# Performance work log

Measured on AMD Instinct MI355X. Metric: run time of the kernel, lower is better.

The kernel has to match this reference:

```python
import math
import jax, jax.numpy as jnp
from jax import lax
import numpy as np

D_MODEL = 1024
BATCH = 4
SEQ = 4096
DEPTH = 1

CTX_LEN = 256
GRID_W = 64
CHUNK = 64
EPS = 1e-6

GLA_HEADS = 4
GLA_DK = 64
GLA_DV = 128
GLA_INNER = GLA_HEADS * GLA_DV
GLA_RANK = 16
GLA_GATE_NORM = 16.0

SSD_HEADS = 8
SSD_P = 64
SSD_N = 64
SSD_GROUPS = 2
SSD_INNER = SSD_HEADS * SSD_P
SSD_CONV_DIM = SSD_INNER + 2 * SSD_GROUPS * SSD_N
CONV_K = 3

D_MIX = GLA_INNER + SSD_INNER
D_FF = -(-8 * D_MODEL // (3 * 256)) * 256

PROJ_SIZES = (GLA_HEADS * GLA_DK, GLA_HEADS * GLA_DK, GLA_INNER, GLA_INNER, 2 * GLA_RANK,
              SSD_INNER, SSD_CONV_DIM, 2 * SSD_HEADS)
D_IN_PROJ = sum(PROJ_SIZES)
PROJ_SPLITS = tuple(int(s) for s in np.cumsum(PROJ_SIZES)[:-1])


def rms_norm(x, g):
    xf = x.astype(jnp.float32)
    y = xf * lax.rsqrt(jnp.mean(xf * xf, axis=-1, keepdims=True) + EPS)
    return (y * g).astype(x.dtype)


def modulate(h, shift, scale):
    return h * (1 + scale[:, None]) + shift[:, None]


def _flip(*arrs):
    return tuple(a[:, ::-1] for a in arrs)


def _chunks(a):
    b, t = a.shape[:2]
    return jnp.moveaxis(a.reshape(b, t // CHUNK, CHUNK, *a.shape[2:]), 1, 0)


def _unchunk(a):
    a = jnp.moveaxis(a, 0, 1)
    return a.reshape(a.shape[0], a.shape[1] * a.shape[2], *a.shape[3:])


def _grid_dwconv(u, w, grid_hw):
    b, t, ch = u.shape
    img = u.reshape(b, grid_hw[0], grid_hw[1], ch)
    out = lax.conv_general_dilated(img, w[:, :, None, :].astype(u.dtype), (1, 1), "SAME",
                                   dimension_numbers=("NHWC", "HWIO", "NHWC"),
                                   feature_group_count=ch)
    return out.reshape(b, t, ch)


def _gla_scan(q, k, v, g, s0):
    mask = jnp.tril(jnp.ones((CHUNK, CHUNK), bool))

    def step(s, inp):
        qc, kc, vc, gc = inp
        cum = jnp.cumsum(gc.astype(jnp.float32), axis=1)
        inter = jnp.einsum("blhk,bhkv->blhv", qc * jnp.exp(cum), s)
        diff = cum[:, :, None] - cum[:, None, :]
        decay = jnp.exp(jnp.where(mask[None, :, :, None, None], diff, -jnp.inf))
        att = jnp.einsum("bihk,bjhk,bijhk->bhij", qc, kc, decay)
        intra = jnp.einsum("bhij,bjhv->bihv", att, vc)
        tot = cum[:, -1]
        s_new = s * jnp.exp(tot)[..., None] + jnp.einsum(
            "blhk,blhv->bhkv", kc * jnp.exp(tot[:, None] - cum), vc)
        return s_new, inter + intra

    s_fin, out = lax.scan(step, s0, (_chunks(q), _chunks(k), _chunks(v), _chunks(g)))
    return _unchunk(out), s_fin


def _ssd_scan(xs, dt, a, bm, cm, s0):
    mask = jnp.tril(jnp.ones((CHUNK, CHUNK), bool))

    def step(s, inp):
        xc, dtc, ac, bc, cc = inp
        cum = jnp.cumsum(ac.astype(jnp.float32), axis=1)
        seg = cum[:, :, None] - cum[:, None, :]
        lmat = jnp.exp(jnp.where(mask[None, :, :, None], seg, -jnp.inf))
        scores = jnp.einsum("bihn,bjhn,bijh->bhij", cc, bc, lmat)
        intra = jnp.einsum("bhij,bjhp->bihp", scores, xc * dtc[..., None])
        inter = jnp.einsum("bihn,bhpn->bihp", cc, s) * jnp.exp(cum)[..., None]
        tot = cum[:, -1]
        w = (jnp.exp(tot[:, None] - cum) * dtc)[..., None]
        s_new = s * jnp.exp(tot)[:, :, None, None] + jnp.einsum("blhn,blhp->bhpn", bc * w, xc)
        return s_new, inter + intra

    s_fin, out = lax.scan(step, s0, (_chunks(xs), _chunks(dt), _chunks(a), _chunks(bm), _chunks(cm)))
    return _unchunk(out), s_fin


def _bidir(scan_fn, ctx_f, ctx_b, lat_f, lat_b, s0):
    yc_f, sc_f = scan_fn(*ctx_f, s0)
    yl_f, _ = scan_fn(*lat_f, sc_f)
    yc_b, sc_b = scan_fn(*_flip(*ctx_b), s0)
    yl_b, _ = scan_fn(*_flip(*lat_b), sc_b)
    return yc_f + yc_b[:, ::-1], yl_f + yl_b[:, ::-1]


def _stream_features(h, grid_hw, w_in, conv_w, conv_b, gla_wg_f, gla_bg_f, gla_wg_b, gla_bg_b,
                     a_log_f, a_log_b, dt_bias_f, dt_bias_b):
    b, t, _ = h.shape
    q, k, v, r, lr, z, xbc, dt_raw = jnp.split(h @ w_in, PROJ_SPLITS, axis=-1)
    heads = lambda arr, n: arr.reshape(b, t, n, -1)
    lr_f, lr_b = jnp.split(lr, 2, axis=-1)
    g_f = heads(jax.nn.log_sigmoid(lr_f @ gla_wg_f + gla_bg_f) / GLA_GATE_NORM, GLA_HEADS)
    g_b = heads(jax.nn.log_sigmoid(lr_b @ gla_wg_b + gla_bg_b) / GLA_GATE_NORM, GLA_HEADS)
    xbc = jax.nn.silu(_grid_dwconv(xbc, conv_w, grid_hw) + conv_b)
    xs, bm, cm = jnp.split(xbc, [SSD_INNER, SSD_INNER + SSD_GROUPS * SSD_N], axis=-1)
    rep = SSD_HEADS // SSD_GROUPS
    dt_f_raw, dt_b_raw = jnp.split(dt_raw, 2, axis=-1)
    dt_f = jax.nn.softplus(dt_f_raw + dt_bias_f)
    dt_b = jax.nn.softplus(dt_b_raw + dt_bias_b)
    return {
        "q": heads(q, GLA_HEADS) * GLA_DK ** -0.5,
        "k": heads(k, GLA_HEADS),
        "v": heads(v, GLA_HEADS),
        "r": r, "g_f": g_f, "g_b": g_b,
        "xs": heads(xs, SSD_HEADS),
        "bm": jnp.repeat(heads(bm, SSD_GROUPS), rep, axis=2),
        "cm": jnp.repeat(heads(cm, SSD_GROUPS), rep, axis=2),
        "dt_f": dt_f, "a_f": dt_f * -jnp.exp(a_log_f),
        "dt_b": dt_b, "a_b": dt_b * -jnp.exp(a_log_b),
        "z": z,
    }


def _merge_heads(f, y_gla, y_ssd, gla_norm, d_skip, ssd_norm, w_out):
    b, t = y_gla.shape[:2]
    o_gla = rms_norm(y_gla, gla_norm) * jax.nn.silu(f["r"]).reshape(b, t, GLA_HEADS, GLA_DV)
    y = (y_ssd + d_skip[:, None] * f["xs"]).reshape(b, t, SSD_INNER) * jax.nn.silu(f["z"])
    o_ssd = rms_norm(y.reshape(b, t, SSD_GROUPS, -1), ssd_norm.reshape(SSD_GROUPS, -1))
    o = jnp.concatenate([o_gla.reshape(b, t, GLA_INNER), o_ssd.reshape(b, t, SSD_INNER)], axis=-1)
    return o @ w_out


def hybrid_mixer(h_ctx, h_lat, rows, w_in, conv_w, conv_b, gla_wg_f, gla_bg_f, gla_wg_b, gla_bg_b,
                 gla_norm, a_log_f, a_log_b, dt_bias_f, dt_bias_b, d_skip, ssd_norm, w_out):
    per_stream = (w_in, conv_w, conv_b, gla_wg_f, gla_bg_f, gla_wg_b, gla_bg_b,
                  a_log_f, a_log_b, dt_bias_f, dt_bias_b)
    fc = _stream_features(h_ctx, (1, h_ctx.shape[1]), *per_stream)
    fl = _stream_features(h_lat, (rows, GRID_W), *per_stream)
    b = h_lat.shape[0]
    gla0 = jnp.zeros((b, GLA_HEADS, GLA_DK, GLA_DV), jnp.float32)
    ssd0 = jnp.zeros((b, SSD_HEADS, SSD_P, SSD_N), jnp.float32)
    gla_in = lambda f, d: (f["q"], f["k"], f["v"], f["g_" + d])
    ssd_in = lambda f, d: (f["xs"], f["dt_" + d], f["a_" + d], f["bm"], f["cm"])
    gla_c, gla_l = _bidir(_gla_scan, gla_in(fc, "f"), gla_in(fc, "b"),
                          gla_in(fl, "f"), gla_in(fl, "b"), gla0)
    ssd_c, ssd_l = _bidir(_ssd_scan, ssd_in(fc, "f"), ssd_in(fc, "b"),
                          ssd_in(fl, "f"), ssd_in(fl, "b"), ssd0)
    y_ctx = _merge_heads(fc, gla_c, ssd_c, gla_norm, d_skip, ssd_norm, w_out)
    y_lat = _merge_heads(fl, gla_l, ssd_l, gla_norm, d_skip, ssd_norm, w_out)
    return y_ctx, y_lat


def swiglu(h, w_gate, w_up, w_down):
    return (jax.nn.silu(h @ w_gate) * (h @ w_up)) @ w_down


def setup_inputs(seed: int = 0) -> dict:
    key = jax.random.key(seed)
    ks = jax.random.split(key, 28)
    f32 = jnp.float32
    nrm = lambda k, shape, scale: jax.random.normal(k, shape, f32) * scale
    gain = lambda k, shape: 1.0 + 0.1 * jax.random.normal(k, shape, f32)

    def dt_bias(k):
        dt = jnp.exp(jax.random.uniform(k, (DEPTH, SSD_HEADS), f32, math.log(1e-3), math.log(1e-1)))
        return dt + jnp.log(-jnp.expm1(-dt))

    def a_log(k):
        return jnp.log(jax.random.uniform(k, (DEPTH, SSD_HEADS), f32, 1.0, 16.0))

    return {
        "x": nrm(ks[0], (BATCH, SEQ, D_MODEL), 1.0),
        "c": nrm(ks[1], (BATCH, D_MODEL), 1.0),
        "ctx": nrm(ks[2], (BATCH, CTX_LEN, D_MODEL), 1.0),
        "c_ctx": nrm(ks[3], (D_MODEL,), 0.5),
        "w_mod": nrm(ks[4], (DEPTH, D_MODEL, 6 * D_MODEL), D_MODEL ** -0.5),
        "b_mod": nrm(ks[5], (DEPTH, 6 * D_MODEL), 0.02),
        "norm_mix_pre": gain(ks[6], (DEPTH, D_MODEL)),
        "norm_mix_post": gain(ks[7], (DEPTH, D_MODEL)),
        "norm_ffn_pre": gain(ks[8], (DEPTH, D_MODEL)),
        "norm_ffn_post": gain(ks[9], (DEPTH, D_MODEL)),
        "w_in": nrm(ks[10], (DEPTH, D_MODEL, D_IN_PROJ), D_MODEL ** -0.5),
        "conv_w": nrm(ks[11], (DEPTH, CONV_K, CONV_K, SSD_CONV_DIM), (CONV_K * CONV_K) ** -0.5),
        "conv_b": nrm(ks[12], (DEPTH, SSD_CONV_DIM), 0.02),
        "gla_wg_f": nrm(ks[13], (DEPTH, GLA_RANK, GLA_HEADS * GLA_DK), GLA_RANK ** -0.5),
        "gla_bg_f": nrm(ks[14], (DEPTH, GLA_HEADS * GLA_DK), 0.1),
        "gla_wg_b": nrm(ks[15], (DEPTH, GLA_RANK, GLA_HEADS * GLA_DK), GLA_RANK ** -0.5),
        "gla_bg_b": nrm(ks[16], (DEPTH, GLA_HEADS * GLA_DK), 0.1),
        "gla_norm": gain(ks[17], (DEPTH, GLA_DV)),
        "a_log_f": a_log(ks[18]),
        "a_log_b": a_log(ks[19]),
        "dt_bias_f": dt_bias(ks[20]),
        "dt_bias_b": dt_bias(ks[21]),
        "d_skip": gain(ks[22], (DEPTH, SSD_HEADS)),
        "ssd_norm": gain(ks[23], (DEPTH, SSD_INNER)),
        "w_out": nrm(ks[24], (DEPTH, D_MIX, D_MODEL), D_MIX ** -0.5),
        "w_gate": nrm(ks[25], (DEPTH, D_MODEL, D_FF), D_MODEL ** -0.5),
        "w_up": nrm(ks[26], (DEPTH, D_MODEL, D_FF), D_MODEL ** -0.5),
        "w_down": nrm(ks[27], (DEPTH, D_FF, D_MODEL), D_FF ** -0.5),
    }


def reference(x, c, ctx, c_ctx, w_mod, b_mod, norm_mix_pre, norm_mix_post, norm_ffn_pre, norm_ffn_post,
              w_in, conv_w, conv_b, gla_wg_f, gla_bg_f, gla_wg_b, gla_bg_b, gla_norm,
              a_log_f, a_log_b, dt_bias_f, dt_bias_b, d_skip, ssd_norm, w_out, w_gate, w_up, w_down):
    rows = x.shape[1] // GRID_W
    x_lat, x_ctx = x, ctx
    for layer in range(DEPTH):
        m_lat = jnp.split(jax.nn.silu(c) @ w_mod[layer] + b_mod[layer], 6, axis=-1)
        m_ctx = jnp.split(jax.nn.silu(c_ctx)[None] @ w_mod[layer] + b_mod[layer], 6, axis=-1)

        h_lat = modulate(rms_norm(x_lat, norm_mix_pre[layer]), m_lat[0], m_lat[1])
        h_ctx = modulate(rms_norm(x_ctx, norm_mix_pre[layer]), m_ctx[0], m_ctx[1])
        y_ctx, y_lat = hybrid_mixer(
            h_ctx, h_lat, rows, w_in[layer], conv_w[layer], conv_b[layer],
            gla_wg_f[layer], gla_bg_f[layer], gla_wg_b[layer], gla_bg_b[layer], gla_norm[layer],
            a_log_f[layer], a_log_b[layer], dt_bias_f[layer], dt_bias_b[layer],
            d_skip[layer], ssd_norm[layer], w_out[layer])

        x_lat = x_lat + m_lat[2][:, None] * rms_norm(y_lat, norm_mix_post[layer])
        f_lat = swiglu(modulate(rms_norm(x_lat, norm_ffn_pre[layer]), m_lat[3], m_lat[4]),
                       w_gate[layer], w_up[layer], w_down[layer])
# ... rest of the reference not shown
```

## Files before the change

### kernel.hip

```cpp
#include <hip/hip_runtime.h>
#include <hip/hip_cooperative_groups.h>
#include <cstdio>
#include <cstdint>
namespace cg = cooperative_groups;
namespace pg8 {
#define PG8_LAS __attribute__((address_space(3)))
typedef unsigned short bf16_t;
typedef short bf16x8 __attribute__((ext_vector_type(8)));
typedef float f32x4 __attribute__((ext_vector_type(4)));
typedef unsigned u32x4 __attribute__((ext_vector_type(4)));
constexpr int BM = 256, BK = 64, HALF = 128, HTB = HALF * BK * 2  , STAGE_BYTES = 8 * HTB, NXCD = 8, WGM = 8;

__host__ __device__ __forceinline__ int lds_byte(int r, int c) { const int st = (r >> 4) * 2 + (c >> 5), rr = r & 15, cc = c & 31, ob = rr * 64 + cc * 2; return st * 1024 + (ob ^ (((ob >> 9) & 1) << 5)); }
__host__ __device__ __forceinline__ void stage_rc(int b, int& R, int& C) { const int st = b / 1024, sb = b % 1024, swz = sb ^ (((sb >> 9) & 1) << 5); R = (st >> 1) * 16 + swz / 64; C = (st & 1) * 32 + (swz % 64) / 2; }
__host__ __device__ __forceinline__ int perm32(int rho) { const int n = rho >> 4, i = rho & 15; return 8 * (i >> 2) + 4 * n + (i & 3); }

struct Unit { int pm, pn; };
struct Gemm { const bf16_t* A; const bf16_t* Bt; int M, N, K; };

struct StaticOrder {
    int nM, nN, nwg, G, c;
    __host__ __device__ void init(int M, int N, int G_, int c_) { nM = M / BM; nN = N / BM; nwg = nM * nN; G = G_; c = c_; }
    __host__ __device__ bool next(int i, Unit& u) const {
        const long L = (long)i * G + c; if (L >= nwg) return false;
// ... 331 lines not shown
#pragma unroll
            for (int jj = 14; jj >= 0; --jj) c[jj] += c[jj + 1];
        }
        OFFS[(d * 4 + qt) * 64 + kk] = d ? c[0] : c[15];
        { const int vcol = tid & 127, q4 = tid >> 7; const bf16* vp = PROJ + (m0 + 16 * q4) * LDP + PV + h * 128 + vcol; unsigned short vv[16];
#pragma unroll
          for (int jj = 0; jj < 16; ++jj) vv[jj] = vp[(size_t)jj * LDP];
          v4u w0, w1; w0.x = vv[0] | ((unsigned)vv[1] << 16); w0.y = vv[2] | ((unsigned)vv[3] << 16); w0.z = vv[4] | ((unsigned)vv[5] << 16); w0.w = vv[6] | ((unsigned)vv[7] << 16);
          w1.x = vv[8] | ((unsigned)vv[9] << 16); w1.y = vv[10] | ((unsigned)vv[11] << 16); w1.z = vv[12] | ((unsigned)vv[13] << 16); w1.w = vv[14] | ((unsigned)vv[15] << 16);
          *(LAS v4u*)(VT + vcol * RS + q4 * 32) = w0; *(LAS v4u*)(VT + vcol * RS + q4 * 32 + 16) = w1; }
        __syncthreads();
        float off = 0.f, tot = 0.f;
#pragma unroll
        for (int q2 = 0; q2 < 4; ++q2) { const float t = OFFS[(d * 4 + q2) * 64 + kk]; tot += t; if (d ? (q2 > qt) : (q2 < qt)) off += t; }
        if (PASS == 0) {
            unsigned pk[8];
#pragma unroll
            for (int jj = 0; jj < 16; jj += 2) pk[jj >> 1] = pk2(kv[jj] * __expf(tot - (c[jj] + off)), kv[jj + 1] * __expf(tot - (c[jj + 1] + off)));
            LAS unsigned char* KT = d ? KT1 : KT0;
            *(LAS v4u*)(KT + kk * RS + qt * 32) = (v4u){pk[0], pk[1], pk[2], pk[3]}; *(LAS v4u*)(KT + kk * RS + qt * 32 + 16) = (v4u){pk[4], pk[5], pk[6], pk[7]};
            if (qt == 0) DECG[(size_t)(ch * 2 + d) * 256 + h * 64 + kk] = __expf(tot);
        } else {
            LAS unsigned char* QE = d ? QE1 : QE0; LAS unsigned char* KE = d ? KE1 : KE0;
#pragma unroll
            for (int jj = 0; jj < 16; ++jj) { const float cu = c[jj] + off; const int tok = 16 * qt + jj;
                *(LAS unsigned short*)(QE + tok * RS + kk * 2) = (unsigned short)f2bf(qv[jj] * __expf(cu)); *(LAS unsigned short*)(KE + tok * RS + kk * 2) = (unsigned short)f2bf(kv[jj] * __expf(-cu)); }
        }
    }
    if (PASS == 0) {
        __syncthreads();
        const int d = wave & 1, kt = wave >> 1; LAS unsigned char* KT = d ? KT1 : KT0;
        const bf16x8 a0 = ldsfrag(KT, 16 * kt + lr, 0, lq), a1 = ldsfrag(KT, 16 * kt + lr, 1, lq);
        bf16* sp = STG + (size_t)((ch * 4 + h) * 2 + d) * 8192;
#pragma unroll
        for (int vt = 0; vt < 8; ++vt) { pg8::f32x4 acc = {0.f, 0.f, 0.f, 0.f};
            acc = MFMA16(a0, ldsfrag(VT, 16 * vt + lr, 0, lq), acc); acc = MFMA16(a1, ldsfrag(VT, 16 * vt + lr, 1, lq), acc);
            v2u o; o.x = pk2(acc[0], acc[1]); o.y = pk2(acc[2], acc[3]); *(v2u*)(sp + (16 * vt + lr) * 64 + 16 * kt + 4 * lq) = o; }
        __syncthreads();
    } else {
        const int it = wave & 3, vh = wave >> 2;
        bf16x8 sf[2][4][2];
#pragma unroll
        for (int d = 0; d < 2; ++d)
#pragma unroll
            for (int v4 = 0; v4 < 4; ++v4)
#pragma unroll
                for (int ks = 0; ks < 2; ++ks) sf[d][v4][ks] = *(const bf16x8*)(STG + (size_t)((ch * 4 + h) * 2 + d) * 8192 + (16 * (4 * vh + v4) + lr) * 64 + 32 * ks + 8 * lq);
        __syncthreads();
        {
            const int ait = wave >> 1;
#pragma unroll
            for (int j2 = 0; j2 < 2; ++j2) { const int jt = 2 * (wave & 1) + j2; pg8::f32x4 af = {0.f, 0.f, 0.f, 0.f}, ab = {0.f, 0.f, 0.f, 0.f};
                if (jt <= ait) { af = MFMA16(ldsfrag(KE0, 16 * jt + lr, 0, lq), ldsfrag(QE0, 16 * ait + lr, 0, lq), af); af = MFMA16(ldsfrag(KE0, 16 * jt + lr, 1, lq), ldsfrag(QE0, 16 * ait + lr, 1, lq), af); }
                if (jt >= ait) { ab = MFMA16(ldsfrag(KE1, 16 * jt + lr, 0, lq), ldsfrag(QE1, 16 * ait + lr, 0, lq), ab); ab = MFMA16(ldsfrag(KE1, 16 * jt + lr, 1, lq), ldsfrag(QE1, 16 * ait + lr, 1, lq), ab); }
                const int i = 16 * ait + lr, j0 = 16 * jt + 4 * lq; float p[4];
#pragma unroll
                for (int r = 0; r < 4; ++r) p[r] = ((j0 + r <= i) ? af[r] : 0.f) + ((j0 + r >= i) ? ab[r] : 0.f);
                v2u o; o.x = pk2(p[0], p[1]); o.y = pk2(p[2], p[3]); *(LAS v2u*)(Pm + i * RS + j0 * 2) = o; }
        }
        __syncthreads();
        pg8::f32x4 acc[4];
#pragma unroll
        for (int v4 = 0; v4 < 4; ++v4) acc[v4] = (pg8::f32x4){0.f, 0.f, 0.f, 0.f};
#pragma unroll
        for (int ks = 0; ks < 2; ++ks) { const bf16x8 bp = ldsfrag(Pm, 16 * it + lr, ks, lq), b0 = ldsfrag(QE0, 16 * it + lr, ks, lq), b1 = ldsfrag(QE1, 16 * it + lr, ks, lq);
#pragma unroll
            for (int v4 = 0; v4 < 4; ++v4) { acc[v4] = MFMA16(ldsfrag(VT, 16 * (4 * vh + v4) + lr, ks, lq), bp, acc[v4]); acc[v4] = MFMA16(sf[0][v4][ks], b0, acc[v4]); acc[v4] = MFMA16(sf[1][v4][ks], b1, acc[v4]); } }
        float ss = 0.f;
#pragma unroll
        for (int v4 = 0; v4 < 4; ++v4) ss += (acc[v4][0] * acc[v4][0] + acc[v4][1] * acc[v4][1]) + (acc[v4][2] * acc[v4][2] + acc[v4][3] * acc[v4][3]);
        ss += bperm(ss, lane ^ 16); ss += bperm(ss, lane ^ 32);
        if (lq == 0) RED[wave * 16 + lr] = ss;
        __syncthreads();
        const float rstd = rsqrtf((RED[wave * 16 + lr] + RED[(wave ^ 4) * 16 + lr]) * (1.f / 128.f) + EPS);
        const size_t m = m0 + 16 * it + lr;
#pragma unroll
        for (int v4 = 0; v4 < 4; ++v4) { const int vcol = 16 * (4 * vh + v4) + 4 * lq; const v2u rr = *(const v2u*)(PROJ + m * LDP + PR + h * 128 + vcol); const f32x4 g = *(const f32x4*)(gla_norm + vcol);
            v2u o; o.x = pk2(acc[v4][0] * rstd * g.x * silu(bflo(rr.x)), acc[v4][1] * rstd * g.y * silu(bfhi(rr.x))); o.y = pk2(acc[v4][2] * rstd * g.z * silu(bflo(rr.y)), acc[v4][3] * rstd * g.w * silu(bfhi(rr.y)));
            *(v2u*)(OMIX + m * 1024 + h * 128 + vcol) = o; }
        __syncthreads();
    }
}

template <int PASS>
__device__ __forceinline__ void ssd_unit(LAS unsigned char* lds, int ch, int g, const bf16* PROJ, const bf16* XBC, const float* At, const float* DTt, bf16* STS, float* DECS, bf16* OMIX,
                                         const float* d_skip, const float* ssd_norm) {
    int tid_o_ = threadIdx.x; asm volatile("" : "+v"(tid_o_)); const int tid = tid_o_, lane = tid & 63, wave = __builtin_amdgcn_readfirstlane(tid >> 6);
    const int lr = lane & 15, lq = lane >> 4;
    LAS unsigned char* CM = lds; LAS unsigned char* BM = lds + 9216; LAS unsigned char* BT = lds + 18432; LAS unsigned char* XT = lds + 27648;
    LAS unsigned char* Mi = lds + 64512;
    LAS float* SC = (LAS float*)(lds + 101376); LAS float* DL = (LAS float*)(lds + 101376 + 2048); LAS float* TOT = (LAS float*)(lds + 101376 + 4096); LAS float* RED = (LAS float*)(lds + 107520);
    const size_t m0 = (size_t)64 * ch;
    {
        const int d = wave >> 2, hl = wave & 3; const size_t ix = ((size_t)d * MALL + m0 + lane) * 8 + 4 * g + hl;
        float v = At[ix]; const float dt = DTt[ix];
#pragma unroll
        for (int o = 1; o < 64; o <<= 1) { const float t = bperm(v, d ? lane + o : lane - o); if (d ? (lane + o < 64) : (lane >= o)) v += t; }
        SC[wave * 64 + lane] = v; DL[wave * 64 + lane] = dt;
        if (lane == (d ? 0 : 63)) TOT[wave] = v;
    }
    if (PASS == 0) {
        { const int n = tid & 63, oct = tid >> 6; const bf16* bp = XBC + (m0 + 8 * oct) * 768 + 512 + 64 * g + n; unsigned short vv[8];
#pragma unroll
          for (int jj = 0; jj < 8; ++jj) vv[jj] = bp[(size_t)jj * 768];
          *(LAS v4u*)(BT + n * RS + oct * 16) = (v4u){vv[0] | ((unsigned)vv[1] << 16), vv[2] | ((unsigned)vv[3] << 16), vv[4] | ((unsigned)vv[5] << 16), vv[6] | ((unsigned)vv[7] << 16)}; }
        __syncthreads();
        {
            const int p = tid & 63, hl = (tid >> 6) & 3, half = tid >> 8; const bf16* xp = XBC + (m0 + 32 * half) * 768 + (4 * g + hl) * 64 + p; float xv[32];
#pragma unroll
            for (int jj = 0; jj < 32; ++jj) xv[jj] = bf1(xp[(size_t)jj * 768]);
#pragma unroll
            for (int d = 0; d < 2; ++d) { const float tot = TOT[d * 4 + hl]; const LAS float* sc = SC + (d * 4 + hl) * 64 + 32 * half; const LAS float* dl = DL + (d * 4 + hl) * 64 + 32 * half;
                LAS unsigned char* dst = XT + ((d * 4 + hl) * 64 + p) * RS + half * 64;
#pragma unroll
                for (int o8 = 0; o8 < 4; ++o8) { unsigned pk[4];
#pragma unroll
                    for (int e = 0; e < 4; ++e) { const int j0 = 8 * o8 + 2 * e; pk[e] = pk2(xv[j0] * __expf(tot - sc[j0]) * dl[j0], xv[j0 + 1] * __expf(tot - sc[j0 + 1]) * dl[j0 + 1]); }
                    *(LAS v4u*)(dst + o8 * 16) = (v4u){pk[0], pk[1], pk[2], pk[3]}; } }
            if (tid < 8) DECS[(size_t)(ch * 2 + (tid >> 2)) * 8 + 4 * g + (tid & 3)] = __expf(TOT[tid]);
        }
        __syncthreads();
        {
            const int hh = 4 * g + (wave & 3), d = wave >> 2; LAS unsigned char* XW = XT + (wave * 64) * RS; bf16* sp = STS + (size_t)((ch * 8 + hh) * 2 + d) * 4096;
#pragma unroll
            for (int nt = 0; nt < 4; ++nt) { const bf16x8 a0 = ldsfrag(BT, 16 * nt + lr, 0, lq), a1 = ldsfrag(BT, 16 * nt + lr, 1, lq);
#pragma unroll
                for (int pt = 0; pt < 4; ++pt) { pg8::f32x4 acc = {0.f, 0.f, 0.f, 0.f};
                    acc = MFMA16(a0, ldsfrag(XW, 16 * pt + lr, 0, lq), acc); acc = MFMA16(a1, ldsfrag(XW, 16 * pt + lr, 1, lq), acc);
                    v2u o; o.x = pk2(acc[0], acc[1]); o.y = pk2(acc[2], acc[3]); *(v2u*)(sp + (16 * pt + lr) * 64 + 16 * nt + 4 * lq) = o; } }
        }
        __syncthreads();
    } else {
        {
#pragma unroll
            for (int i2 = 0; i2 < 2; ++i2) { const int idx = tid + NT * i2, tok = idx >> 4, c8 = (idx & 15) * 8;
                const v4u u = *(const v4u*)(XBC + (m0 + tok) * 768 + 512 + ((c8 < 64) ? 64 * g + c8 : 128 + 64 * g + (c8 - 64)));
                *(LAS v4u*)(((c8 < 64) ? BM : CM) + tok * RS + (c8 & 63) * 2) = u; }
            const int p = tid & 63, hl = (tid >> 6) & 3, half = tid >> 8; const bf16* xp = XBC + (m0 + 32 * half) * 768 + (4 * g + hl) * 64 + p; unsigned short xv[32];
#pragma unroll
            for (int jj = 0; jj < 32; ++jj) xv[jj] = xp[(size_t)jj * 768];
            LAS unsigned char* dst = XT + (hl * 64 + p) * RS + half * 64;
#pragma unroll
            for (int o8 = 0; o8 < 4; ++o8) *(LAS v4u*)(dst + o8 * 16) = (v4u){xv[8 * o8] | ((unsigned)xv[8 * o8 + 1] << 16), xv[8 * o8 + 2] | ((unsigned)xv[8 * o8 + 3] << 16), xv[8 * o8 + 4] | ((unsigned)xv[8 * o8 + 5] << 16), xv[8 * o8 + 6] | ((unsigned)xv[8 * o8 + 7] << 16)};
        }
        const int hl = wave >> 1, ih = wave & 1, hh = 4 * g + hl;
        bf16x8 sf[2][4][2];
#pragma unroll
        for (int d = 0; d < 2; ++d)
#pragma unroll
            for (int pt = 0; pt < 4; ++pt)
#pragma unroll
                for (int ks = 0; ks < 2; ++ks) sf[d][pt][ks] = *(const bf16x8*)(STS + (size_t)((ch * 8 + hh) * 2 + d) * 4096 + (16 * pt + lr) * 64 + 32 * ks + 8 * lq);
        __syncthreads();
        {
            const int ait = wave >> 1, i = 16 * ait + lr;
#pragma unroll
            for (int j2 = 0; j2 < 2; ++j2) { const int jt = 2 * (wave & 1) + j2, j0 = 16 * jt + 4 * lq; pg8::f32x4 cb = {0.f, 0.f, 0.f, 0.f};
                cb = MFMA16(ldsfrag(BM, 16 * jt + lr, 0, lq), ldsfrag(CM, 16 * ait + lr, 0, lq), cb); cb = MFMA16(ldsfrag(BM, 16 * jt + lr, 1, lq), ldsfrag(CM, 16 * ait + lr, 1, lq), cb);
#pragma unroll
                for (int h4 = 0; h4 < 4; ++h4) { const float sfi = SC[h4 * 64 + i], sbi = SC[(4 + h4) * 64 + i]; float p[4];
#pragma unroll
                    for (int r = 0; r < 4; ++r) { const int j = j0 + r; float w = 0.f;
                        if (j <= i) w += __expf(sfi - SC[h4 * 64 + j]) * DL[h4 * 64 + j];
                        if (j >= i) w += __expf(sbi - SC[(4 + h4) * 64 + j]) * DL[(4 + h4) * 64 + j];
                        p[r] = cb[r] * w; }
                    v2u o; o.x = pk2(p[0], p[1]); o.y = pk2(p[2], p[3]); *(LAS v2u*)(Mi + (h4 * 64 + i) * RS + j0 * 2) = o; } }
        }
        __syncthreads();
        LAS unsigned char* XTh = XT + (hl * 64) * RS; LAS unsigned char* Mh = Mi + (hl * 64) * RS;
        float rs2[2]; float yv[2][4][4];
#pragma unroll
        for (int i2 = 0; i2 < 2; ++i2) { const int it = 2 * ih + i2, i = 16 * it + lr; const size_t m = m0 + i;
            pg8::f32x4 ai[4], af[4], ab[4];
#pragma unroll
            for (int pt = 0; pt < 4; ++pt) { ai[pt] = (pg8::f32x4){0.f, 0.f, 0.f, 0.f}; af[pt] = ai[pt]; ab[pt] = ai[pt]; }
#pragma unroll
            for (int ks = 0; ks < 2; ++ks) { const bf16x8 bm = ldsfrag(Mh, i, ks, lq), bc = ldsfrag(CM, i, ks, lq);
#pragma unroll
                for (int pt = 0; pt < 4; ++pt) { ai[pt] = MFMA16(ldsfrag(XTh, 16 * pt + lr, ks, lq), bm, ai[pt]); af[pt] = MFMA16(sf[0][pt][ks], bc, af[pt]); ab[pt] = MFMA16(sf[1][pt][ks], bc, ab[pt]); } }
            const float ef = __expf(SC[hl * 64 + i]), eb = __expf(SC[(4 + hl) * 64 + i]), ds = d_skip[hh]; float ss = 0.f;
#pragma unroll
            for (int pt = 0; pt < 4; ++pt) { const int p0 = 16 * pt + 4 * lq; const v2u z = *(const v2u*)(PROJ + m * LDP + PZ + hh * 64 + p0);
                const float zz[4] = {bflo(z.x), bfhi(z.x), bflo(z.y), bfhi(z.y)};
#pragma unroll
                for (int r = 0; r < 4; ++r) { const float xs = bf1(*(const LAS unsigned short*)(XTh + (p0 + r) * RS + i * 2));
                    const float y = (ai[pt][r] + ef * af[pt][r] + eb * ab[pt][r] + ds * xs) * silu(zz[r]); yv[i2][pt][r] = y; ss += y * y; } }
            ss += bperm(ss, lane ^ 16); ss += bperm(ss, lane ^ 32);
            if (lq == 0) RED[wave * 32 + i2 * 16 + lr] = ss;
        }
        __syncthreads();
#pragma unroll
        for (int i2 = 0; i2 < 2; ++i2) { float t = 0.f;
#pragma unroll
            for (int h4 = 0; h4 < 4; ++h4) t += RED[(2 * h4 + ih) * 32 + i2 * 16 + lr];
            rs2[i2] = rsqrtf(t * (1.f / 256.f) + EPS); }
#pragma unroll
        for (int i2 = 0; i2 < 2; ++i2) { const size_t m = m0 + 16 * (2 * ih + i2) + lr;
#pragma unroll
            for (int pt = 0; pt < 4; ++pt) { const int col = 256 * g + 64 * hl + 16 * pt + 4 * lq; const f32x4 gn = *(const f32x4*)(ssd_norm + col);
                v2u o; o.x = pk2(yv[i2][pt][0] * rs2[i2] * gn.x, yv[i2][pt][1] * rs2[i2] * gn.y); o.y = pk2(yv[i2][pt][2] * rs2[i2] * gn.z, yv[i2][pt][3] * rs2[i2] * gn.w);
                *(v2u*)(OMIX + m * 1024 + 512 + col) = o; } }
        __syncthreads();
    }
}

__global__ void __launch_bounds__(NT, 2) fwd_kernel(Args args) {
    extern __shared__ __attribute__((aligned(16))) unsigned char lds_raw[];
    LAS unsigned char* lds = (LAS unsigned char*)lds_raw;
    const int bl = blockIdx.x; constexpr int NGW = GRID * NW;
    { volatile LAS unsigned* misc = (volatile LAS unsigned*)(lds + 131072 + 320); if (threadIdx.x < 32) misc[threadIdx.x] = 0u; }
    __syncthreads();
    const XcdBarrier gbar = xcd_barrier_post((unsigned*)(args.ws) + 4096, (volatile LAS unsigned*)(lds + 131072 + 320) + 8);
#define PHASE_IDS int tid_o_ = threadIdx.x; asm volatile("" : "+v"(tid_o_)); const int tid = tid_o_, lane = tid & 63, wave = __builtin_amdgcn_readfirstlane(tid >> 6), gw = bl * NW + wave; (void)lane; (void)wave; (void)gw;
    unsigned char* ws = args.ws;
    const float* x = args.in[0]; const float* cvec = args.in[1]; const float* ctx = args.in[2]; const float* c_ctx = args.in[3];
    const float* w_mod = args.in[4]; const float* b_mod = args.in[5];
    const float* g_mix_pre = args.in[6]; const float* g_mix_post = args.in[7]; const float* g_ffn_pre = args.in[8]; const float* g_ffn_post = args.in[9];
    const float* w_in = args.in[10]; const float* conv_w = args.in[11]; const float* conv_b = args.in[12];
    const float* wg_f = args.in[13]; const float* bg_f = args.in[14]; const float* wg_b = args.in[15]; const float* bg_b = args.in[16];
    const float* gla_norm = args.in[17]; const float* a_log_f = args.in[18]; const float* a_log_b = args.in[19];
    const float* dt_bias_f = args.in[20]; const float* dt_bias_b = args.in[21]; const float* d_skip = args.in[22]; const float* ssd_norm = args.in[23];
    const float* w_out = args.in[24]; const float* w_gate = args.in[25]; const float* w_up = args.in[26]; const float* w_down = args.in[27];
    float* out = args.out;
    float* MODP = (float*)(ws + WS_MODP); float* MODF = (float*)(ws + WS_MODF);
    bf16* Win_t = (bf16*)(ws + WS_WIN); bf16* Wout_t = (bf16*)(ws + WS_WOUT);
    bf16* Wgu_t = (bf16*)(ws + WS_G); bf16* Wdn_t = (bf16*)(ws + WS_G + 12 * MiB);
    bf16* H = (bf16*)out;
    bf16* R1 = (bf16*)(ws + WS_R1);
    bf16* PROJ = (bf16*)(ws + WS_PROJ);
    float* Yf = (float*)(ws + WS_PROJ);
    bf16* ACT = (bf16*)(ws + WS_PROJ);
    float* GT = (float*)(ws + WS_G);
    float* DTt = (float*)(ws + WS_SMALL + SM_DT);
    float* At = (float*)(ws + WS_SMALL + SM_A);
    float* DECG = (float*)(ws + WS_SMALL + SM_DECG);
    float* DECS = (float*)(ws + WS_SMALL + SM_DECS);
    bf16* STG = (bf16*)(ws + WS_ST);
    bf16* STS = (bf16*)(ws + WS_ST + 34 * MiB);
    float* Ff = (float*)(ws + WS_ST);

#ifndef NO_P0
    {
        PHASE_IDS
        for (int i = tid; i < 5 * 1024; i += NT) { const int r = i >> 10, k = i & 1023; const float v = (r < 4) ? cvec[r * 1024 + k] : c_ctx[k];
            ((LAS float*)(lds + 16384 * r + 12288))[k] = silu(v); }
        __syncthreads();
        LAS float* scr = (LAS float*)(lds + wave * 16384);
        constexpr int I_IN = 16 * 90, I_OUT = 16 * 32, I_MOD = 96 * 8;
        for (int it = gw; it < I_IN + I_OUT + I_MOD; it += NGW) {
            int r = it;
            if (r < I_IN) { const int kb = r / 90, nb = r % 90; const int dst = (nb < 48) ? 32 * nb : (nb == 48) ? 2816 : (nb < 89) ? 32 * (nb - 1) : 2848;
                transpose_item(w_in, 1024, DIN, Win_t, dst, 64 * kb, 32 * nb, scr, lane); continue; }
            r -= I_IN;
            if (r < I_OUT) { const int kb = r / 32, nb = r % 32; transpose_item(w_out, 1024, 1024, Wout_t, 32 * nb, 64 * kb, 32 * nb, scr, lane); continue; }
            r -= I_OUT;
            { const int ng = r % 96, ks = r / 96; const int n = 64 * ng + lane; float a0 = 0.f, a1 = 0.f, a2 = 0.f, a3 = 0.f, a4 = 0.f;
#pragma unroll 8
              for (int k = 128 * ks; k < 128 * ks + 128; ++k) { const float w = w_mod[(size_t)k * 6144 + n];
                  a0 += ((LAS float*)(lds + 16384 * 0 + 12288))[k] * w; a1 += ((LAS float*)(lds + 16384 * 1 + 12288))[k] * w; a2 += ((LAS float*)(lds + 16384 * 2 + 12288))[k] * w;
                  a3 += ((LAS float*)(lds + 16384 * 3 + 12288))[k] * w; a4 += ((LAS float*)(lds + 16384 * 4 + 12288))[k] * w; }
              float* p = MODP + (size_t)(ks * 5) * 6144 + n; p[0] = a0; p[6144] = a1; p[2 * 6144] = a2; p[3 * 6144] = a3; p[4 * 6144] = a4; }
        }
    }
#endif
    xcd_barrier(gbar);

#ifndef NO_P1
    {
        PHASE_IDS
        LAS float* T = (LAS float*)lds;
        const int b = bl >> 6;
        for (int i = tid; i < 4096; i += NT) { const int which = i >> 10, d = i & 1023, r = (which < 2) ? b : 4, e = (which & 1) * 1024 + d;
            float s = b_mod[e];
#pragma unroll
            for (int ks = 0; ks < 8; ++ks) s += MODP[(size_t)(ks * 5 + r) * 6144 + e];
            T[i] = s; }
        if (bl < 60) { const int e5 = bl * NT + tid, r = e5 / 6144, e = e5 % 6144; float s = b_mod[e];
#pragma unroll
            for (int ks = 0; ks < 8; ++ks) s += MODP[(size_t)(ks * 5 + r) * 6144 + e];
            MODF[e5] = s; }
        __syncthreads();
        _Pragma("unroll 1") for (int i = 0; i < 9; ++i) {
            int m; const float* src; int toff;
            if (i < 8) { m = 64 * bl + 8 * wave + i; src = x + (size_t)m * D; toff = 0; }
            else { if (wave >= 4) break; m = MLAT + 4 * bl + wave; src = ctx + (size_t)(4 * bl + wave) * D; toff = 2048; }
            f32x4 v[4]; float ss = 0.f;
#pragma unroll
            for (int j = 0; j < 4; ++j) { v[j] = *(const f32x4*)(src + 4 * (lane + 64 * j)); ss += (v[j].x * v[j].x + v[j].y * v[j].y) + (v[j].z * v[j].z + v[j].w * v[j].w); }
#pragma unroll
            for (int o = 1; o < 64; o <<= 1) ss += shx(ss, o, lane);
            const float rstd = rsqrtf(ss * (1.f / D) + EPS);
#pragma unroll
            for (int j = 0; j < 4; ++j) { const int d0 = 4 * (lane + 64 * j); const f32x4 g = *(const f32x4*)(g_mix_pre + d0);
                const f32x4 sh = *(LAS f32x4*)(T + toff + d0), sc = *(LAS f32x4*)(T + toff + 1024 + d0);
                const f32x4 h = (v[j] * rstd * g) * (sc + 1.0f) + sh;
                v2u w; w.x = pk2(h.x, h.y); w.y = pk2(h.z, h.w); *(v2u*)(H + (size_t)m * D + d0) = w; }
        }
    }
#endif
    xcd_barrier(gbar);

#ifndef NO_P2
    {
        pg8::Gemm g{H, Win_t, MALL, 3072, 1024}; pg8::StaticOrder S; S.init(MALL, 3072, GRID, bl);
        pg8::EpiProj E{PROJ};
        pg8::gemm_phase<pg8::EpiProj, pg8::StaticOrder, true, true>(lds, g, S, E);
    }
#endif
    xcd_barrier(gbar);

#ifndef NO_P3
    {
        PHASE_IDS
        bf16* XBC = R1;
        for (int it = bl; it < 816 + NCH; it += GRID) {
            PHASE_IDS
            if (it < 816) {
                const int ch = it / 3, third = it % 3, ch0 = third * 256 + 8 * (tid & 31), sub = tid >> 5;
                f32x4 cb0 = *(const f32x4*)(conv_b + ch0), cb1 = *(const f32x4*)(conv_b + ch0 + 4);
                for (int q = 0; q < 4; ++q) {
                    const int t = sub + 16 * q; float acc[8] = {cb0.x, cb0.y, cb0.z, cb0.w, cb1.x, cb1.y, cb1.z, cb1.w};
                    const bool lat = ch < NCHL; const int bb = lat ? (ch >> 6) : ((ch - 256) >> 2), cc = lat ? (ch & 63) : ((ch - 256) & 3);
#pragma unroll
                    for (int dr = -1; dr <= 1; ++dr) {
                        if (!lat && dr != 0) continue;
                        if (lat && (cc + dr < 0 || cc + dr > 63)) continue;
#pragma unroll
                        for (int dc = -1; dc <= 1; ++dc) {
                            int mrow;
                            if (lat) { const int tt = t + dc; if (tt < 0 || tt > 63) continue; mrow = bb * SEQ + (cc + dr) * 64 + tt; }
                            else { const int tt = cc * 64 + t + dc; if (tt < 0 || tt > 255) continue; mrow = MLAT + bb * CTX + tt; }
                            const v4u xv = *(const v4u*)(PROJ + (size_t)mrow * LDP + PX + ch0);
                            const float* wp = conv_w + ((dr + 1) * 3 + (dc + 1)) * 768 + ch0; const f32x4 w0 = *(const f32x4*)wp, w1 = *(const f32x4*)(wp + 4);
                            acc[0] += w0.x * bflo(xv.x); acc[1] += w0.y * bfhi(xv.x); acc[2] += w0.z * bflo(xv.y); acc[3] += w0.w * bfhi(xv.y);
                            acc[4] += w1.x * bflo(xv.z); acc[5] += w1.y * bfhi(xv.z); acc[6] += w1.z * bflo(xv.w); acc[7] += w1.w * bfhi(xv.w);
                        }
                    }
                    v4u o; o.x = pk2(silu(acc[0]), silu(acc[1])); o.y = pk2(silu(acc[2]), silu(acc[3])); o.z = pk2(silu(acc[4]), silu(acc[5])); o.w = pk2(silu(acc[6]), silu(acc[7]));
                    *(v4u*)(XBC + (size_t)(64 * ch + t) * 768 + ch0) = o;
                }
            } else {
                const int ch = it - 816; LAS float* LR = (LAS float*)lds;
                { const int idx = tid * 4, tok = idx >> 5, col = idx & 31; const v2u u = *(const v2u*)(PROJ + (size_t)(64 * ch + tok) * LDP + PLR + col);
                  LR[idx] = bflo(u.x); LR[idx + 1] = bfhi(u.x); LR[idx + 2] = bflo(u.y); LR[idx + 3] = bfhi(u.y); }
                __syncthreads();
                const int d = tid >> 8, col = tid & 255; const float* wg = d ? wg_b : wg_f; float wr[16];
#pragma unroll
                for (int r = 0; r < 16; ++r) wr[r] = wg[r * 256 + col];
                const float bg = (d ? bg_b : bg_f)[col]; float* Gd = GT + (size_t)d * MALL * 256;
                for (int t = 0; t < 64; ++t) { float dot = bg;
#pragma unroll
                    for (int r = 0; r < 16; ++r) dot += LR[t * 32 + 16 * d + r] * wr[r];
                    Gd[(size_t)(64 * ch + t) * 256 + col] = logsigmoid(dot) * (1.0f / 16.0f); }
#pragma unroll
                for (int i = 0; i < 2; ++i) { const int idx = tid + NT * i, tok = idx >> 4, dh = idx & 15, dd = dh >> 3, hh = dh & 7; const size_t m = 64 * ch + tok;
                    const float raw = bf1(PROJ[m * LDP + PDT + dh]); const float dt = softplus(raw + (dd ? dt_bias_b : dt_bias_f)[hh]);
                    DTt[((size_t)dd * MALL + m) * 8 + hh] = dt; At[((size_t)dd * MALL + m) * 8 + hh] = -dt * __expf((dd ? a_log_b : a_log_f)[hh]); }
                __syncthreads();
            }
        }
    }
#endif
    xcd_barrier(gbar);

    bf16* OMIX = (bf16*)out;
    {
        const bf16* XBC = R1;
        _Pragma("unroll 1") for (int u = bl; u < 4 * NCH + 2 * NCH; u += GRID) {
            if (u < 4 * NCH) gla_unit<0>(lds, u >> 2, u & 3, PROJ, GT, STG, DECG, OMIX, gla_norm);
            else { const int v = u - 4 * NCH; ssd_unit<0>(lds, v >> 1, v & 1, PROJ, XBC, At, DTt, STS, DECS, OMIX, d_skip, ssd_norm); }
        }
    }
    xcd_barrier(gbar);
    {
        PHASE_IDS
        const int gt = bl * NT + tid;
        if (gt < 65536) {
            const int chain = gt >> 11, b = chain >> 3, h = (chain >> 1) & 3, d = chain & 1, e = 4 * (gt & 2047);
            float s0 = 0.f, s1 = 0.f, s2 = 0.f, s3 = 0.f;
            for (int st = 0; st < 68; st += 4) {
                v2u loc[4]; f32x4 dec[4]; bf16* ad[4];
#pragma unroll
                for (int u = 0; u < 4; ++u) { const int ch = chain_chunk(b, d, st + u); ad[u] = STG + (size_t)((ch * 4 + h) * 2 + d) * 8192 + e; loc[u] = *(const v2u*)ad[u];
                    dec[u] = *(const f32x4*)(DECG + (size_t)(ch * 2 + d) * 256 + h * 64 + (e & 63)); }
#pragma unroll
                for (int u = 0; u < 4; ++u) { v2u o; o.x = pk2(s0, s1); o.y = pk2(s2, s3); *(v2u*)ad[u] = o;
                    s0 = s0 * dec[u].x + bflo(loc[u].x); s1 = s1 * dec[u].y + bfhi(loc[u].x); s2 = s2 * dec[u].z + bflo(loc[u].y); s3 = s3 * dec[u].w + bfhi(loc[u].y); }
            }
        } else {
            const int g2 = gt - 65536, chain = g2 >> 10, b = chain >> 4, hh = (chain >> 1) & 7, d = chain & 1, e = 4 * (g2 & 1023);
            float s0 = 0.f, s1 = 0.f, s2 = 0.f, s3 = 0.f;
            for (int st = 0; st < 68; st += 4) {
                v2u loc[4]; float dec[4]; bf16* ad[4];
#pragma unroll
                for (int u = 0; u < 4; ++u) { const int ch = chain_chunk(b, d, st + u); ad[u] = STS + (size_t)((ch * 8 + hh) * 2 + d) * 4096 + e; loc[u] = *(const v2u*)ad[u];
                    dec[u] = DECS[(size_t)(ch * 2 + d) * 8 + hh]; }
#pragma unroll
                for (int u = 0; u < 4; ++u) { v2u o; o.x = pk2(s0, s1); o.y = pk2(s2, s3); *(v2u*)ad[u] = o;
                    s0 = s0 * dec[u] + bflo(loc[u].x); s1 = s1 * dec[u] + bfhi(loc[u].x); s2 = s2 * dec[u] + bflo(loc[u].y); s3 = s3 * dec[u] + bfhi(loc[u].y); }
            }
        }
    }
    xcd_barrier(gbar);
    {
        const bf16* XBC = R1;
        _Pragma("unroll 1") for (int u = bl; u < 4 * NCHL + 2 * NCHL; u += GRID) {
            if (u < 4 * NCHL) gla_unit<1>(lds, u >> 2, u & 3, PROJ, GT, STG, DECG, OMIX, gla_norm);
            else { const int v = u - 4 * NCHL; ssd_unit<1>(lds, v >> 1, v & 1, PROJ, XBC, At, DTt, STS, DECS, OMIX, d_skip, ssd_norm); }
        }
    }
    xcd_barrier(gbar);

#ifndef NO_P7
    {
        pg8::Gemm g{OMIX, Wout_t, MLAT, 1024, 1024}; pg8::StaticOrder S; S.init(MLAT, 1024, GRID, bl);
        pg8::EpiF32 E{Yf};
        pg8::gemm_phase<pg8::EpiF32, pg8::StaticOrder, true, true>(lds, g, S, E);
    }
#endif
    xcd_barrier(gbar);

#ifndef NO_P7b
    {
        PHASE_IDS
        LAS float* T = (LAS float*)lds;
        const int b = bl >> 6; bf16* H2 = R1;
        for (int i = tid; i < 3072; i += NT) T[i] = MODF[(size_t)b * 6144 + 2048 + i];
        __syncthreads();
        _Pragma("unroll 1") for (int i = 0; i < 8; ++i) {
            const int m = 64 * bl + 8 * wave + i;
            f32x4 v[4]; float ss = 0.f;
#pragma unroll
            for (int j = 0; j < 4; ++j) { v[j] = *(const f32x4*)(Yf + (size_t)m * D + 4 * (lane + 64 * j)); ss += (v[j].x * v[j].x + v[j].y * v[j].y) + (v[j].z * v[j].z + v[j].w * v[j].w); }
#pragma unroll
            for (int o = 1; o < 64; o <<= 1) ss += shx(ss, o, lane);
            const float rstd = rsqrtf(ss * (1.f / D) + EPS); float s2 = 0.f;
#pragma unroll
            for (int j = 0; j < 4; ++j) { const int d0 = 4 * (lane + 64 * j); const f32x4 g = *(const f32x4*)(g_mix_post + d0), xv = *(const f32x4*)(x + (size_t)m * D + d0), gt = *(LAS f32x4*)(T + d0);
                v[j] = xv + gt * (v[j] * rstd * g); *(f32x4*)(out + (size_t)m * D + d0) = v[j];
                s2 += (v[j].x * v[j].x + v[j].y * v[j].y) + (v[j].z * v[j].z + v[j].w * v[j].w); }
#pragma unroll
            for (int o = 1; o < 64; o <<= 1) s2 += shx(s2, o, lane);
            const float rstd2 = rsqrtf(s2 * (1.f / D) + EPS);
#pragma unroll
            for (int j = 0; j < 4; ++j) { const int d0 = 4 * (lane + 64 * j); const f32x4 g = *(const f32x4*)(g_ffn_pre + d0), sh = *(LAS f32x4*)(T + 1024 + d0), sc = *(LAS f32x4*)(T + 2048 + d0);
                const f32x4 h = (v[j] * rstd2 * g) * (sc + 1.0f) + sh; v2u w; w.x = pk2(h.x, h.y); w.y = pk2(h.z, h.w); *(v2u*)(H2 + (size_t)m * D + d0) = w; }
        }
        LAS float* scr = (LAS float*)(lds + wave * 16384);
        constexpr int I_G = 16 * 88, I_D = 44 * 32;
        for (int it = gw; it < 2 * I_G + I_D; it += NGW) {
            int r = it;
            if (r < 2 * I_G) { const int up = r >= I_G; if (up) r -= I_G; const int kb = r / 88, nb = r % 88;
                transpose_item(up ? w_up : w_gate, 1024, DFF, Wgu_t, 256 * (nb >> 2) + 32 * (nb & 3) + (up ? 128 : 0), 64 * kb, 32 * nb, scr, lane); continue; }
            r -= 2 * I_G;
            { const int kb = r / 32, nb = r % 32; transpose_item(w_down, DFF, 1024, Wdn_t, 32 * nb, 64 * kb, 32 * nb, scr, lane); }
        }
    }
#endif
    xcd_barrier(gbar);

#ifndef NO_P8
    {
        pg8::Gemm g{R1, Wgu_t, MLAT, 2 * DFF, 1024}; pg8::StaticOrder S; S.init(MLAT, 2 * DFF, GRID, bl);
        pg8::EpiSwiglu E{ACT};
        pg8::gemm_phase<pg8::EpiSwiglu, pg8::StaticOrder, true, true>(lds, g, S, E);
    }
#endif
    xcd_barrier(gbar);

#ifndef NO_P9
    {
        pg8::Gemm g{ACT, Wdn_t, MLAT, 1024, DFF}; pg8::StaticOrder S; S.init(MLAT, 1024, GRID, bl);
        pg8::EpiF32 E{Ff};
        pg8::gemm_phase<pg8::EpiF32, pg8::StaticOrder, true, true>(lds, g, S, E);
    }
#endif
    xcd_barrier(gbar);

#ifndef NO_P9b
    {
        PHASE_IDS
        LAS float* T = (LAS float*)lds; const int b = bl >> 6;
        for (int i = tid; i < 1024; i += NT) T[i] = MODF[(size_t)b * 6144 + 5 * 1024 + i];
        __syncthreads();
        _Pragma("unroll 1") for (int i = 0; i < 8; ++i) {
            const int m = 64 * bl + 8 * wave + i;
            f32x4 v[4]; float ss = 0.f;
#pragma unroll
            for (int j = 0; j < 4; ++j) { v[j] = *(const f32x4*)(Ff + (size_t)m * D + 4 * (lane + 64 * j)); ss += (v[j].x * v[j].x + v[j].y * v[j].y) + (v[j].z * v[j].z + v[j].w * v[j].w); }
#pragma unroll
            for (int o = 1; o < 64; o <<= 1) ss += shx(ss, o, lane);
            const float rstd = rsqrtf(ss * (1.f / D) + EPS);
#pragma unroll
            for (int j = 0; j < 4; ++j) { const int d0 = 4 * (lane + 64 * j); const f32x4 g = *(const f32x4*)(g_ffn_post + d0), xv = *(const f32x4*)(out + (size_t)m * D + d0), gt = *(LAS f32x4*)(T + d0);
                *(f32x4*)(out + (size_t)m * D + d0) = xv + gt * (v[j] * rstd * g); }
        }
    }
#endif
}

extern "C" void kernel_launch(void* const* d_in, const int* in_sizes, int n_in, void* d_out, int out_size, void* d_ws, size_t ws_size, hipStream_t stream) {
    static int ready = 0;
    if (ready == 0) {
        if (n_in != 28 || out_size != MLAT * D || ws_size < WS_END) { fprintf(stderr, "kernel_launch: unexpected shapes (n_in %d out %d ws %zu)\n", n_in, out_size, ws_size); ready = -1; return; }
        if (hipFuncSetAttribute((const void*)fwd_kernel, hipFuncAttributeMaxDynamicSharedMemorySize, LDS_BYTES) != hipSuccess) { fprintf(stderr, "kernel_launch: hipFuncSetAttribute failed\n"); ready = -1; return; }
        int per_cu = 0, dev = 0, cus = 0; hipGetDevice(&dev); hipDeviceGetAttribute(&cus, hipDeviceAttributeMultiprocessorCount, dev);
        hipOccupancyMaxActiveBlocksPerMultiprocessor(&per_cu, (const void*)fwd_kernel, NT, LDS_BYTES);
        if (per_cu < 1 || cus < GRID) { fprintf(stderr, "kernel_launch: occupancy %d blocks/CU on %d CUs: cannot co-reside %d blocks\n", per_cu, cus, GRID); ready = -1; return; }
        (void)hipGetLastError();
        ready = 1;
    }
    if (ready < 0) return;
    Args a{};
    for (int i = 0; i < 28; ++i) a.in[i] = (const float*)d_in[i];
    a.out = (float*)d_out; a.ws = (unsigned char*)d_ws;
    if (hipMemsetAsync(d_ws, 0, 1 << 20, stream) != hipSuccess) { fprintf(stderr, "kernel_launch: memset failed\n"); return; }
    hipLaunchKernelGGL(fwd_kernel, dim3(GRID), dim3(NT), LDS_BYTES, stream, a);
    const hipError_t e = hipPeekAtLastError();
    if (e != hipSuccess) fprintf(stderr, "kernel_launch: launch failed: %s\n", hipGetErrorString(e));
}
```

Measured before the change: 884.6 us.

## Compute gate low-rank and dt projection columns in-phase instead of padded GEMM tile

The main input-projection GEMM now covers only the first 2816 output columns, which drops the last 256-wide tile column that held just the 48 useful low-rank gate and dt columns plus padding. Those 48 columns are computed per 64-token chunk inside phase 3 with a small MFMA split-K across 8 waves, reduced through LDS, and kept in fp32 rather than rounded to bf16. This removes wasted padded GEMM work but adds per-chunk re-reads of H and an LDS reduction to phase 3.

```diff
diff --git a/kernel.hip b/kernel.hip
--- a/kernel.hip
+++ b/kernel.hip
@@ -657,7 +657,7 @@
 
 #ifndef NO_P2
     {
-        pg8::Gemm g{H, Win_t, MALL, 3072, 1024}; pg8::StaticOrder S; S.init(MALL, 3072, GRID, bl);
+        pg8::Gemm g{H, Win_t, MALL, 2816, 1024}; pg8::StaticOrder S; S.init(MALL, 2816, GRID, bl);
         pg8::EpiProj E{PROJ};
         pg8::gemm_phase<pg8::EpiProj, pg8::StaticOrder, true, true>(lds, g, S, E);
     }
@@ -695,9 +695,37 @@
                     *(v4u*)(XBC + (size_t)(64 * ch + t) * 768 + ch0) = o;
                 }
             } else {
-                const int ch = it - 816; LAS float* LR = (LAS float*)lds;
-                { const int idx = tid * 4, tok = idx >> 5, col = idx & 31; const v2u u = *(const v2u*)(PROJ + (size_t)(64 * ch + tok) * LDP + PLR + col);
-                  LR[idx] = bflo(u.x); LR[idx + 1] = bfhi(u.x); LR[idx + 2] = bflo(u.y); LR[idx + 3] = bfhi(u.y); }
+                const int ch = it - 816; LAS float* PART = (LAS float*)lds; LAS float* LR = (LAS float*)(lds + 98304); LAS float* DTR = (LAS float*)(lds + 106496);
+                {
+                    const int lr_ = lane & 15, lq_ = lane >> 4; pg8::f32x4 acc[4][3];
+#pragma unroll
+                    for (int rt = 0; rt < 4; ++rt)
+#pragma unroll
+                        for (int ct = 0; ct < 3; ++ct) acc[rt][ct] = (pg8::f32x4){0.f, 0.f, 0.f, 0.f};
+                    const bf16* hp = H + (size_t)(64 * ch + lr_) * D + 128 * wave + 8 * lq_; const bf16* wp = Win_t + (size_t)(2816 + lr_) * D + 128 * wave + 8 * lq_;
+#pragma unroll
+                    for (int ks = 0; ks < 4; ++ks) { bf16x8 af[4], bfr[3];
+#pragma unroll
+                        for (int rt = 0; rt < 4; ++rt) af[rt] = *(const bf16x8*)(hp + (size_t)(16 * rt) * D + 32 * ks);
+#pragma unroll
+                        for (int ct = 0; ct < 3; ++ct) bfr[ct] = *(const bf16x8*)(wp + (size_t)(16 * ct) * D + 32 * ks);
+#pragma unroll
+                        for (int rt = 0; rt < 4; ++rt)
+#pragma unroll
+                            for (int ct = 0; ct < 3; ++ct) acc[rt][ct] = MFMA16(af[rt], bfr[ct], acc[rt][ct]); }
+#pragma unroll
+                    for (int rt = 0; rt < 4; ++rt)
+#pragma unroll
+                        for (int ct = 0; ct < 3; ++ct)
+#pragma unroll
+                            for (int r = 0; r < 4; ++r) PART[(wave * 64 + 16 * rt + 4 * lq_ + r) * 48 + 16 * ct + lr_] = acc[rt][ct][r];
+                }
+                __syncthreads();
+#pragma unroll
+                for (int i = 0; i < 6; ++i) { const int idx = tid + NT * i, tok = idx / 48, col = idx % 48; float v = 0.f;
+#pragma unroll
+                    for (int w8 = 0; w8 < 8; ++w8) v += PART[(w8 * 64 + tok) * 48 + col];
+                    if (col < 32) LR[tok * 32 + col] = v; else DTR[tok * 16 + col - 32] = v; }
                 __syncthreads();
                 const int d = tid >> 8, col = tid & 255; const float* wg = d ? wg_b : wg_f; float wr[16];
 #pragma unroll
@@ -709,7 +737,7 @@
                     Gd[(size_t)(64 * ch + t) * 256 + col] = logsigmoid(dot) * (1.0f / 16.0f); }
 #pragma unroll
                 for (int i = 0; i < 2; ++i) { const int idx = tid + NT * i, tok = idx >> 4, dh = idx & 15, dd = dh >> 3, hh = dh & 7; const size_t m = 64 * ch + tok;
-                    const float raw = bf1(PROJ[m * LDP + PDT + dh]); const float dt = softplus(raw + (dd ? dt_bias_b : dt_bias_f)[hh]);
+                    const float raw = DTR[tok * 16 + dh]; const float dt = softplus(raw + (dd ? dt_bias_b : dt_bias_f)[hh]);
                     DTt[((size_t)dd * MALL + m) * 8 + hh] = dt; At[((size_t)dd * MALL + m) * 8 + hh] = -dt * __expf((dd ? a_log_b : a_log_f)[hh]); }
                 __syncthreads();
             }
```

Measured after the change: 883.0 us. Within noise of the previous version (-0.2%).
